# Kernel optimization log

Hardware: AMD Instinct MI355X
Metric: run time of the kernel (lower is better)

Reference implementation:

```python
"""Hybrid bidirectional encoder trunk: 4 interleaved layers (Fourier mixer, windowed GQA with sinks, differential attention, Fourier mixer), each followed by a conv-gated MLP, every sub-layer adaLN-modulated by a per-sequence conditioning vector.

Inputs:
  x_prompt (BATCH, SEQ, D_MODEL), x_sample (DEC_BATCH, DEC_SEQ, D_MODEL)
  c_prompt (BATCH, D_MODEL), c_sample (DEC_BATCH, D_MODEL)
  weights stacked over layers (adaLN, norms, channel mixer) or over the layers of each mixer type.
Outputs: (y_prompt (BATCH, SEQ, D_MODEL), y_sample (DEC_BATCH, DEC_SEQ, D_MODEL)).
"""
import math
import jax, jax.numpy as jnp
from jax import lax

D_MODEL = 1024
BATCH = 2
SEQ = 16384
DEPTH = 4
DEC_BATCH = 32
DEC_SEQ = 2048

N_MIXERS = 3
N_A = (DEPTH + 2) // 3
N_B = (DEPTH + 1) // 3
N_C = DEPTH // 3
FNET_GROUPS = 4
FNET_GROUP_DIM = D_MODEL // FNET_GROUPS
HEAD_DIM = 64
SWA_Q_HEADS = D_MODEL // HEAD_DIM
SWA_KV_HEADS = 4
SWA_GROUP = SWA_Q_HEADS // SWA_KV_HEADS
WINDOW = 128
BLOCK = 128
DIFF_HEADS = D_MODEL // (2 * HEAD_DIM)
D_DIFF = DIFF_HEADS * 2 * HEAD_DIM
D_FF = 2816
CONV_WIDTH = 3
ROPE_THETA = 10000.0
EPS = 1e-6
NEG = -1e30


def rms_norm(x, g):
    xf = x.astype(jnp.float32)
    y = xf * lax.rsqrt(jnp.mean(xf * xf, axis=-1, keepdims=True) + EPS)
    return (y * g.astype(jnp.float32)).astype(x.dtype)


def rope_tables(seq):
    inv = 1.0 / (ROPE_THETA ** (jnp.arange(0, HEAD_DIM, 2, dtype=jnp.float32) / HEAD_DIM))
    ang = jnp.arange(seq, dtype=jnp.float32)[:, None] * inv[None, :]
    return jnp.cos(ang), jnp.sin(ang)


def apply_rope(x, cos, sin):
    half = HEAD_DIM // 2
    shp = (1, cos.shape[0]) + (1,) * (x.ndim - 3) + (half,)
    c = cos.reshape(shp)
    s = sin.reshape(shp)
    xf = x.astype(jnp.float32)
    x1, x2 = xf[..., :half], xf[..., half:]
    return jnp.concatenate([x1 * c - x2 * s, x2 * c + x1 * s], axis=-1).astype(x.dtype)


def fourier_mixer(h, w_o, b_o):
    B, S, D = h.shape
    hg = h.astype(jnp.float32).reshape(B, S, FNET_GROUPS, FNET_GROUP_DIM)
    f = jnp.fft.fftn(hg, axes=(1, 3), norm="ortho").real
    return f.reshape(B, S, D).astype(h.dtype) @ w_o + b_o


def windowed_gqa(h, w_qkv, q_g, k_g, sink, w_o, cos, sin):
    B, S, _ = h.shape
    nq = SWA_Q_HEADS * HEAD_DIM
    nkv = SWA_KV_HEADS * HEAD_DIM
    qkv = h @ w_qkv
    q = qkv[..., :nq].reshape(B, S, SWA_KV_HEADS, SWA_GROUP, HEAD_DIM)
    k = qkv[..., nq:nq + nkv].reshape(B, S, SWA_KV_HEADS, HEAD_DIM)
    v = qkv[..., nq + nkv:].reshape(B, S, SWA_KV_HEADS, HEAD_DIM)
    q = apply_rope(rms_norm(q, q_g), cos, sin)
    k = apply_rope(rms_norm(k, k_g), cos, sin)
    pad = ((0, 0), (BLOCK, BLOCK), (0, 0), (0, 0))
    kp = jnp.pad(k, pad)
    vp = jnp.pad(v, pad)
    nb = S // BLOCK
    qb = jnp.moveaxis(q.reshape(B, nb, BLOCK, SWA_KV_HEADS, SWA_GROUP, HEAD_DIM), 1, 0)
    sink_f = sink.astype(jnp.float32).reshape(SWA_KV_HEADS, SWA_GROUP)[None, :, :, None, None]
    scale = HEAD_DIM ** -0.5

    def block(args):
        n, q_blk = args
        start = n * BLOCK
        k_blk = lax.dynamic_slice_in_dim(kp, start, 3 * BLOCK, axis=1)
        v_blk = lax.dynamic_slice_in_dim(vp, start, 3 * BLOCK, axis=1)
        s = jnp.einsum('bqhgd,bkhd->bhgqk', q_blk, k_blk).astype(jnp.float32) * scale
        qi = start + jnp.arange(BLOCK)
        kj = start - BLOCK + jnp.arange(3 * BLOCK)
        valid = (jnp.abs(qi[:, None] - kj[None, :]) <= WINDOW) & (kj >= 0)[None, :] & (kj < S)[None, :]
        s = jnp.where(valid, s, NEG)
        m = jnp.maximum(jnp.max(s, axis=-1, keepdims=True), sink_f)
        e = jnp.exp(s - m)
        denom = jnp.sum(e, axis=-1, keepdims=True) + jnp.exp(sink_f - m)
        p = (e / denom).astype(v_blk.dtype)
        return jnp.einsum('bhgqk,bkhd->bqhgd', p, v_blk)

    o = lax.map(block, (jnp.arange(nb), qb))
    o = jnp.moveaxis(o, 0, 1).reshape(B, S, nq)
    return o @ w_o


def diff_attention(h, w_qkv, q_g, k_g, lq1, lk1, lq2, lk2, subln_g, w_o, cos, sin, lambda_init):
    B, S, _ = h.shape
    nqk = DIFF_HEADS * 2 * HEAD_DIM
    qkv = h @ w_qkv
    q = qkv[..., :nqk].reshape(B, S, DIFF_HEADS, 2, HEAD_DIM)
    k = qkv[..., nqk:2 * nqk].reshape(B, S, DIFF_HEADS, 2, HEAD_DIM)
    v = qkv[..., 2 * nqk:].reshape(B, S, DIFF_HEADS, 2 * HEAD_DIM)
    q = apply_rope(rms_norm(q, q_g), cos, sin)
    k = apply_rope(rms_norm(k, k_g), cos, sin)
    f32 = jnp.float32
    lam = (jnp.exp(jnp.sum(lq1.astype(f32) * lk1.astype(f32)))
           - jnp.exp(jnp.sum(lq2.astype(f32) * lk2.astype(f32))) + lambda_init)
    nb = S // BLOCK
    qb = jnp.moveaxis(q.reshape(B, nb, BLOCK, DIFF_HEADS, 2, HEAD_DIM), 1, 0)
    scale = HEAD_DIM ** -0.5

    def block(q_blk):
        s = jnp.einsum('bqhcd,bkhcd->bhcqk', q_blk, k).astype(f32) * scale
        p = jax.nn.softmax(s, axis=-1)
        a = (p[:, :, 0] - lam * p[:, :, 1]).astype(v.dtype)
        return jnp.einsum('bhqk,bkhe->bqhe', a, v)

    o = lax.map(block, qb)
    o = jnp.moveaxis(o, 0, 1).reshape(B, S, DIFF_HEADS, 2 * HEAD_DIM)
    o = rms_norm(o, subln_g) * (1.0 - lambda_init)
    return o.reshape(B, S, D_DIFF) @ w_o


def conv_glu_ffn(h, w_gate, w_up, conv_w, conv_b, w_down):
    g = h @ w_gate
    u = h @ w_up
    gp = jnp.pad(g, ((0, 0), (1, 1), (0, 0)))
    g = gp[:, :-2] * conv_w[0] + gp[:, 1:-1] * conv_w[1] + gp[:, 2:] * conv_w[2] + conv_b
    return (jax.nn.silu(g) * u) @ w_down


def _trunk(x, c, p):
    S = x.shape[1]
    cos, sin = rope_tables(S)
    c_act = jax.nn.silu(c)
    for i in range(DEPTH):
        mod = c_act @ p["ada_w"][i] + p["ada_b"][i]
        sh1, sc1, g1, sh2, sc2, g2 = jnp.split(mod[:, None, :], 6, axis=-1)
        h = rms_norm(x, p["norm1_g"][i]) * (1 + sc1) + sh1
        kind, j = i % N_MIXERS, i // N_MIXERS
        if kind == 0:
            y = fourier_mixer(h, p["fnet_w"][j], p["fnet_b"][j])
        elif kind == 1:
            y = windowed_gqa(h, p["swa_w_qkv"][j], p["swa_q_g"][j], p["swa_k_g"][j],
                             p["swa_sink"][j], p["swa_w_o"][j], cos, sin)
        else:
            lambda_init = 0.8 - 0.6 * math.exp(-0.3 * i)
            y = diff_attention(h, p["diff_w_qkv"][j], p["diff_q_g"][j], p["diff_k_g"][j],
                               p["diff_lq1"][j], p["diff_lk1"][j], p["diff_lq2"][j], p["diff_lk2"][j],
                               p["diff_subln_g"][j], p["diff_w_o"][j], cos, sin, lambda_init)
        x = x + g1 * y
        h = rms_norm(x, p["norm2_g"][i]) * (1 + sc2) + sh2
        x = x + g2 * conv_glu_ffn(h, p["ffn_w_gate"][i], p["ffn_w_up"][i], p["ffn_conv_w"][i],
                                  p["ffn_conv_b"][i], p["ffn_w_down"][i])
    return x


def setup_inputs(seed: int = 0) -> dict:
    key = jax.random.key(seed)
    ks = jax.random.split(key, 40)
    cnt = [0]

    def nrm(shape, scale):
        k = ks[cnt[0]]
        cnt[0] += 1
        return jax.random.normal(k, shape, jnp.float32) * scale

    D = D_MODEL
    qkv_swa = (SWA_Q_HEADS + 2 * SWA_KV_HEADS) * HEAD_DIM
    qkv_diff = 3 * D_DIFF
    nq = SWA_Q_HEADS * HEAD_DIM
    return {
        "x_prompt": nrm((BATCH, SEQ, D), 1.0),
        "x_sample": nrm((DEC_BATCH, DEC_SEQ, D), 1.0),
        "c_prompt": nrm((BATCH, D), 1.0),
        "c_sample": nrm((DEC_BATCH, D), 1.0),
        "ada_w": nrm((DEPTH, D, 6 * D), 0.5 * D ** -0.5),
        "ada_b": nrm((DEPTH, 6 * D), 0.02),
        "norm1_g": 1.0 + nrm((DEPTH, D), 0.02),
        "norm2_g": 1.0 + nrm((DEPTH, D), 0.02),
        "fnet_w": nrm((N_A, D, D), D ** -0.5),
        "fnet_b": nrm((N_A, D), 0.02),
        "swa_w_qkv": nrm((N_B, D, qkv_swa), D ** -0.5),
        "swa_q_g": 1.0 + nrm((N_B, HEAD_DIM), 0.02),
        "swa_k_g": 1.0 + nrm((N_B, HEAD_DIM), 0.02),
        "swa_sink": nrm((N_B, SWA_Q_HEADS), 0.5),
        "swa_w_o": nrm((N_B, nq, D), nq ** -0.5),
        "diff_w_qkv": nrm((N_C, D, qkv_diff), D ** -0.5),
        "diff_q_g": 1.0 + nrm((N_C, HEAD_DIM), 0.02),
        "diff_k_g": 1.0 + nrm((N_C, HEAD_DIM), 0.02),
        "diff_lq1": nrm((N_C, HEAD_DIM), 0.1),
        "diff_lk1": nrm((N_C, HEAD_DIM), 0.1),
        "diff_lq2": nrm((N_C, HEAD_DIM), 0.1),
        "diff_lk2": nrm((N_C, HEAD_DIM), 0.1),
        "diff_subln_g": 1.0 + nrm((N_C, 2 * HEAD_DIM), 0.02),
        "diff_w_o": nrm((N_C, D_DIFF, D), D_DIFF ** -0.5),
        "ffn_w_gate": nrm((DEPTH, D, D_FF), D ** -0.5),
        "ffn_w_up": nrm((DEPTH, D, D_FF), D ** -0.5),
        "ffn_conv_w": nrm((DEPTH, CONV_WIDTH, D_FF), CONV_WIDTH ** -0.5),
        "ffn_conv_b": nrm((DEPTH, D_FF), 0.02),
        "ffn_w_down": nrm((DEPTH, D_FF, D), D_FF ** -0.5),
    }


def reference(x_prompt, x_sample, c_prompt, c_sample, ada_w, ada_b, norm1_g, norm2_g,
              fnet_w, fnet_b, swa_w_qkv, swa_q_g, swa_k_g, swa_sink, swa_w_o,
              diff_w_qkv, diff_q_g, diff_k_g, diff_lq1, diff_lk1, diff_lq2, diff_lk2,
              diff_subln_g, diff_w_o, ffn_w_gate, ffn_w_up, ffn_conv_w, ffn_conv_b, ffn_w_down):
    p = {
        "ada_w": ada_w, "ada_b": ada_b, "norm1_g": norm1_g, "norm2_g": norm2_g,
        "fnet_w": fnet_w, "fnet_b": fnet_b,
        "swa_w_qkv": swa_w_qkv, "swa_q_g": swa_q_g, "swa_k_g": swa_k_g,
        "swa_sink": swa_sink, "swa_w_o": swa_w_o,
        "diff_w_qkv": diff_w_qkv, "diff_q_g": diff_q_g, "diff_k_g": diff_k_g,
        "diff_lq1": diff_lq1, "diff_lk1": diff_lk1, "diff_lq2": diff_lq2, "diff_lk2": diff_lk2,
        "diff_subln_g": diff_subln_g, "diff_w_o": diff_w_o,
        "ffn_w_gate": ffn_w_gate, "ffn_w_up": ffn_w_up, "ffn_conv_w": ffn_conv_w,
        "ffn_conv_b": ffn_conv_b, "ffn_w_down": ffn_w_down,
    }
    y_prompt = _trunk(x_prompt, c_prompt, p)
    y_sample = _trunk(x_sample, c_sample, p)
    return (y_prompt, y_sample)
```

## Files before the change

kernel.hip:

```cpp
#include <hip/hip_runtime.h>
#include <hip/hip_cooperative_groups.h>
#include <cstdio>
#include <cstdint>
#include <cmath>
#include <type_traits>
namespace cg = cooperative_groups;

#define LAS __attribute__((address_space(3)))
#define GAS __attribute__((address_space(1)))
typedef unsigned short bf16_t;
typedef short bf16x8 __attribute__((ext_vector_type(8)));
typedef short s16x4 __attribute__((ext_vector_type(4)));
typedef float f32x4 __attribute__((ext_vector_type(4)));
typedef float f32x2 __attribute__((ext_vector_type(2)));
typedef float f32x16 __attribute__((ext_vector_type(16)));
typedef unsigned u32x4 __attribute__((ext_vector_type(4)));
typedef unsigned u32x2 __attribute__((ext_vector_type(2)));

constexpr int T = 98304, TP = 32768, SP = 16384, SS = 2048, DM = 1024, FF = 2816, NSEQ = 34;
constexpr float EPS = 1e-6f;
constexpr float LOG2E = 1.4426950408889634f;
constexpr size_t MiB = 1u << 20;
constexpr size_t WS_DC = 1 * MiB, WS_D1 = WS_DC + 262144, WS_D2 = WS_D1 + 131072, WS_TWP = WS_D2 + 131072, WS_TWS = WS_TWP + 131072;
constexpr size_t WS_ROPE = 2 * MiB, WS_MOD = 6 * MiB;
constexpr size_t WS_FNET = 10 * MiB, WS_SWAQKV = 14 * MiB, WS_SWAWO = 17 * MiB, WS_DIFFQKV = 19 * MiB, WS_DIFFWO = 25 * MiB;
constexpr size_t WS_GU = 27 * MiB, GU_STRIDE = (size_t)5632 * 1024 * 2, WS_DOWN = 71 * MiB, DOWN_STRIDE = (size_t)1024 * 2816 * 2;
constexpr size_t WS_HALO = 96 * MiB, WS_H = 130 * MiB, WS_BIG = 322 * MiB, WS_VT = 706 * MiB, WS_END = 898 * MiB;
static_assert(WS_GU + 4 * GU_STRIDE <= WS_DOWN && WS_DOWN + 4 * DOWN_STRIDE <= WS_HALO, "ws map");
static_assert(WS_HALO + (size_t)3072 * 2816 * 4 <= WS_H && WS_H + (size_t)T * 1024 * 2 <= WS_BIG && WS_BIG + (size_t)T * 2048 * 2 <= WS_VT, "ws map");
static_assert(WS_BIG + (size_t)T * FF * 2 <= WS_END && WS_VT + (size_t)T * 1024 * 2 <= WS_END, "ws map");
constexpr int LDS_BYTES = 147456;

__device__ __forceinline__ unsigned cvt_pk_bf16(float lo, float hi) { unsigned r; asm volatile("v_cvt_pk_bf16_f32 %0, %1, %2" : "=v"(r) : "v"(lo), "v"(hi)); return r; }
__device__ __forceinline__ float bf2f(unsigned short b) { return __uint_as_float(((unsigned)b) << 16); }
__device__ __forceinline__ unsigned short f2bf(float f) { return (unsigned short)(cvt_pk_bf16(f, 0.f) & 0xffffu); }
__device__ __forceinline__ int seq_of(int row) { return row < TP ? (row >> 14) : 2 + ((row - TP) >> 11); }
__device__ __forceinline__ int pos_of(int row) { return row < TP ? (row & (SP - 1)) : ((row - TP) & (SS - 1)); }
__device__ __forceinline__ float wave_sum(float v) {
#pragma unroll
    for (int o = 1; o < 64; o <<= 1) v += __shfl_xor(v, o);
    return v;
}

namespace pg8 {
constexpr int BM = 256, BK = 64, HALF = 128, HTB = HALF * BK * 2, STAGE_BYTES = 8 * HTB;
__host__ __device__ __forceinline__ int lds_byte(int r, int c) { const int st = (r >> 4) * 2 + (c >> 5), rr = r & 15, cc = c & 31, ob = rr * 64 + cc * 2; return st * 1024 + (ob ^ (((ob >> 9) & 1) << 5)); }
__host__ __device__ __forceinline__ void stage_rc(int b, int& R, int& C) { const int st = b / 1024, sb = b % 1024, swz = sb ^ (((sb >> 9) & 1) << 5); R = (st >> 1) * 16 + swz / 64; C = (st & 1) * 32 + (swz % 64) / 2; }
__host__ __device__ __forceinline__ int perm32(int rho) { const int n = rho >> 4, i = rho & 15; return 8 * (i >> 2) + 4 * n + (i & 3); }
struct Unit { int pm, pn, z; };
__device__ __forceinline__ void tile_of(int L, int nM, int nN, int& pm, int& pn) {
    const int nwg = nM * nN; int wgid = L;
    { const int q = nwg / 8, r = nwg % 8, xcd = wgid % 8, off = wgid / 8; wgid = (xcd < r ? xcd * (q + 1) : r * (q + 1) + (xcd - r) * q) + off; }
    const int nig = 8 * nN, gid = wgid / nig, fm = gid * 8, gsz = (nM - fm) < 8 ? (nM - fm) : 8;
    pm = fm + ((wgid % nig) % gsz); pn = (wgid % nig) / gsz;
}
template <class P>
// ... 180 lines not shown
            const int blk = u.pm * 4 + ai * 2 + wr;
            const bool first = blk < 512 ? ((blk & 255) == 0) : (((blk - 512) & 31) == 0);
            const bool lastb = blk < 512 ? ((blk & 255) == 255) : (((blk - 512) & 31) == 31);
            float hp[8], hn[8];
#pragma unroll
            for (int q = 0; q < 2; ++q) { f32x4 a = (f32x4){0.f, 0.f, 0.f, 0.f}, b = a;
                if (!first) a = *(const f32x4*)(Gh + (size_t)(2 * (blk - 1) + 1) * FF + colb + 4 * q);
                if (!lastb) b = *(const f32x4*)(Gh + (size_t)(2 * (blk + 1)) * FF + colb + 4 * q);
#pragma unroll
                for (int j = 0; j < 4; ++j) { hp[4 * q + j] = a[j]; hn[4 * q + j] = b[j]; } }
#pragma unroll
            for (int n = 0; n < 2; ++n)
#pragma unroll
                for (int j = 0; j < 4; ++j) { const int cidx = 4 * n + j; float rup[4], rdn[4];
#pragma unroll
                    for (int m = 0; m < 4; ++m) { const float gv = acc[ai][0][m][n][j]; rup[m] = __shfl(gv, src_up); rdn[m] = __shfl(gv, src_dn); }
#pragma unroll
                    for (int m = 0; m < 4; ++m) {
                        const float prev = (fr == 0) ? (m == 0 ? hp[cidx] : rup[m == 0 ? 0 : m - 1]) : rup[m];
                        const float nextv = (fr == 15) ? (m == 3 ? hn[cidx] : rdn[m == 3 ? 3 : m + 1]) : rdn[m];
                        const float cv = w0[cidx] * prev + w1[cidx] * acc[ai][0][m][n][j] + w2[cidx] * nextv + bb[cidx];
                        const float sg = __builtin_amdgcn_rcpf(1.0f + __expf(-cv));
                        acc[ai][0][m][n][j] = cv * sg * acc[ai][1][m][n][j]; } }
#pragma unroll
            for (int m = 0; m < 4; ++m) { const int row = u.pm * 256 + ai * 128 + wr * 64 + m * 16 + fr; const f32x4 v0 = acc[ai][0][m][0], v1 = acc[ai][0][m][1]; u32x4 w;
                w.x = cvt_pk_bf16(v0[0], v0[1]); w.y = cvt_pk_bf16(v0[2], v0[3]); w.z = cvt_pk_bf16(v1[0], v1[1]); w.w = cvt_pk_bf16(v1[2], v1[3]);
                *(u32x4*)(act + (size_t)row * FF + colb) = w; }
        }
    }
};
struct ProbF0 {
// ... 71 lines not shown
    }
};

__device__ __forceinline__ int crow(int r, int hi) { return (r & 3) + 8 * (r >> 2) + 4 * hi; }
struct AttnArgs {
    const bf16_t* QK; int ldq;
    const bf16_t* VT;
    bf16_t* O;
    int seq0, S, qpos0;
    int qcol0, kcol, vrow0, ocol0;
    int kt_lo, kt_hi;
    float sink2a, sink2b;
    float lam, post;
    const float* subg;
};
template <int MODE>
__device__ __forceinline__ void attn_unit(unsigned char* lds, const AttnArgs& a) {
    constexpr int KW = MODE == 0 ? 64 : 128, DV = MODE == 0 ? 64 : 128, NDB = DV / 32, KPB = (KW + 8) * 2, VPB = 144, NLD = MODE == 0 ? 1 : 2;
    constexpr int KBUF = 64 * KPB, VBUF = DV * VPB;
    int tid = threadIdx.x; asm volatile("" : "+v"(tid));
    const int lane = tid & 63, r32 = lane & 31, hi = lane >> 5; const int wid = __builtin_amdgcn_readfirstlane(tid >> 6), wg = wid >> 2, wq = wid & 3;
    const int qrow = a.seq0 + a.qpos0 + wq * 32 + r32;
    bf16x8 qr[4];
    { const bf16_t* qp = a.QK + (size_t)qrow * a.ldq + a.qcol0 + wg * 64 + hi * 8;
#pragma unroll
      for (int d0 = 0; d0 < 4; ++d0) qr[d0] = *(const bf16x8*)(qp + d0 * 16); }
    const int coff = MODE == 0 ? 0 : wg * 64;
    const int qi = a.qpos0 + wq * 32 + r32;
    f32x16 o[NDB];
#pragma unroll
    for (int i = 0; i < NDB; ++i)
#pragma unroll
        for (int r = 0; r < 16; ++r) o[i][r] = 0.f;
    float mref = -1e30f, lrun = 0.f;
    u32x4 kreg[NLD], vreg[NLD];
    const int NT = a.kt_hi - a.kt_lo;
    auto gload_k = [&](int kt) {
#pragma unroll
        for (int i = 0; i < NLD; ++i) { const int idx = tid + 512 * i; const int key = MODE == 0 ? idx >> 3 : idx >> 4, ch = MODE == 0 ? idx & 7 : idx & 15;
            kreg[i] = *(const u32x4*)(a.QK + (size_t)(a.seq0 + kt * 64 + key) * a.ldq + a.kcol + ch * 8); } };
    auto gload_v = [&](int kt) {
#pragma unroll
        for (int i = 0; i < NLD; ++i) { const int idx = tid + 512 * i; const int d = idx >> 3, ch = idx & 7;
            vreg[i] = *(const u32x4*)(a.VT + (size_t)(a.vrow0 + d) * T + a.seq0 + kt * 64 + ch * 8); } };
    auto st_k = [&](int buf) {
#pragma unroll
        for (int i = 0; i < NLD; ++i) { const int idx = tid + 512 * i; const int key = MODE == 0 ? idx >> 3 : idx >> 4, ch = MODE == 0 ? idx & 7 : idx & 15;
            *(u32x4*)(lds + buf * KBUF + key * KPB + ch * 16) = kreg[i]; } };
    auto st_v = [&](int buf) {
#pragma unroll
        for (int i = 0; i < NLD; ++i) { const int idx = tid + 512 * i; const int d = idx >> 3, ch = idx & 7;
            unsigned char* dp = lds + 2 * KBUF + buf * VBUF + d * VPB + (ch >> 1) * 32 + (ch & 1) * 8; *(u32x2*)dp = (u32x2){vreg[i].x, vreg[i].y}; *(u32x2*)(dp + 16) = (u32x2){vreg[i].z, vreg[i].w}; } };
    auto stepf = [&](int t, auto HASQK_, auto HASPV_, f32x16 (&p)[2], f32x16 (&s)[2]) {
        constexpr bool HASQK = decltype(HASQK_)::value, HASPV = decltype(HASPV_)::value;
        if (t + 1 < NT) gload_k(a.kt_lo + t + 1);
        if (t < NT) gload_v(a.kt_lo + t);
        const unsigned char* Ks = lds + (t & 1) * KBUF + r32 * KPB + (coff + 8 * hi) * 2;
        const unsigned char* Vs = lds + 2 * KBUF + ((t + 1) & 1) * VBUF + r32 * VPB + 16 * hi;
        const f32x16 zz = (f32x16){0.f, 0.f, 0.f, 0.f, 0.f, 0.f, 0.f, 0.f, 0.f, 0.f, 0.f, 0.f, 0.f, 0.f, 0.f, 0.f};
// ... 13 lines not shown
                if ((j & 1) == 0) { pw[kb][(j >> 1) & 1].x = w0; pw[kb][(j >> 1) & 1].y = w1; } else { pw[kb][(j >> 1) & 1].z = w0; pw[kb][(j >> 1) & 1].w = w1; } }
            __builtin_amdgcn_sched_barrier(0);
        }
        if (HASPV) { lrun += sum0 + sum1;
#pragma unroll
            for (int kb = 0; kb < 2; ++kb)
#pragma unroll
                for (int kg = 0; kg < 2; ++kg) pk[kb][kg] = __builtin_bit_cast(bf16x8, pw[kb][kg]); }
        bool resc = false; float alpha = 1.f;
        if (HASQK) {
            if (MODE == 0) { const int kp0 = (a.kt_lo + t) * 64;
#pragma unroll
                for (int kb = 0; kb < 2; ++kb)
#pragma unroll
                    for (int r = 0; r < 16; ++r) { const int dlt = qi - (kp0 + 32 * kb + crow(r, hi)); if (dlt > 128 || dlt < -128) s[kb][r] = -INFINITY; } }
            float m0 = fmaxf(fmaxf(s[0][0], s[0][1]), s[1][0]), m1 = fmaxf(fmaxf(s[0][2], s[0][3]), s[1][1]); m0 = fmaxf(fmaxf(m0, s[1][2]), s[1][3]);
#pragma unroll
            for (int r = 4; r < 16; r += 4) { m0 = fmaxf(fmaxf(m0, s[0][r]), s[0][r + 1]); m1 = fmaxf(fmaxf(m1, s[0][r + 2]), s[0][r + 3]); m0 = fmaxf(fmaxf(m0, s[1][r]), s[1][r + 1]); m1 = fmaxf(fmaxf(m1, s[1][r + 2]), s[1][r + 3]); }
            float rm = fmaxf(m0, m1); rm = fmaxf(rm, __shfl_xor(rm, 32));
            resc = __any(rm - mref > 8.0f);
            if (resc) { const float mnew = fmaxf(mref, rm); alpha = __builtin_amdgcn_exp2f(mref - mnew); mref = mnew; }
        }
        __builtin_amdgcn_sched_barrier(0);
        constexpr int NPV = 4 * NDB, EPG = 32 / NPV;
        if (HASPV) {
            bf16x8 vf[NPV];
            auto vread = [&](int jj) { const int i = jj >> 2, kb = (jj >> 1) & 1, kg = jj & 1; vf[jj] = *(const bf16x8*)(Vs + 32 * i * VPB + (32 * kb + 16 * kg) * 2); };
            vread(0); vread(1); vread(2);
#pragma unroll
            for (int jj = 0; jj < NPV; ++jj) {
                if (jj + 3 < NPV) vread(jj + 3);
                o[jj >> 2] = __builtin_amdgcn_mfma_f32_32x32x16_bf16(vf[jj], pk[(jj >> 1) & 1][jj & 1], o[jj >> 2], 0, 0, 0);
                if (HASQK) {
#pragma unroll
                    for (int q = 0; q < EPG; ++q) { const int e = jj * EPG + q; s[e >> 4][e & 15] = __builtin_amdgcn_exp2f(s[e >> 4][e & 15] - mref); }
                    asm volatile("" : "+v"(s[(jj * EPG) >> 4])); }
                __builtin_amdgcn_sched_barrier(0);
            }
        } else if (HASQK) {
#pragma unroll
            for (int e = 0; e < 32; ++e) s[e >> 4][e & 15] = __builtin_amdgcn_exp2f(s[e >> 4][e & 15] - mref);
        }
        if (resc) { lrun *= alpha;
#pragma unroll
            for (int i = 0; i < NDB; ++i)
#pragma unroll
                for (int r = 0; r < 16; ++r) o[i][r] *= alpha; }
        if (t + 1 < NT) st_k((t + 1) & 1);
        if (t < NT) st_v(t & 1);
        __syncthreads();
    };
    __syncthreads();
    gload_k(a.kt_lo); st_k(0);
    __syncthreads();
    f32x16 sA[2], sB[2];
    {
        const std::true_type TT{}; const std::false_type FF_{};
        stepf(0, TT, FF_, sB, sA);
        for (int t = 1; t < NT - 1; t += 2) { stepf(t, TT, TT, sA, sB); stepf(t + 1, TT, TT, sB, sA); }
        stepf(NT - 1, TT, TT, sA, sB);
        stepf(NT, FF_, TT, sB, sA);
    }
    const float ltot = lrun + __shfl_xor(lrun, 32);
    if (MODE == 0) {
        const float sk = wg == 0 ? a.sink2a : a.sink2b; const float mf = fmaxf(mref, sk), al = __builtin_amdgcn_exp2f(mref - mf);
        const float inv = al / (ltot * al + __builtin_amdgcn_exp2f(sk - mf));
        bf16_t* op = a.O + (size_t)qrow * 1024 + a.ocol0 + wg * 64 + 4 * hi;
#pragma unroll
        for (int i = 0; i < NDB; ++i)
#pragma unroll
            for (int rq = 0; rq < 4; ++rq) { u32x2 w; w.x = cvt_pk_bf16(o[i][4 * rq] * inv, o[i][4 * rq + 1] * inv); w.y = cvt_pk_bf16(o[i][4 * rq + 2] * inv, o[i][4 * rq + 3] * inv);
                *(u32x2*)(op + 32 * i + 8 * rq) = w; }
    } else {
        const float inv = 1.0f / ltot;
        float* X = (float*)lds;
        if (wg == 1) {
#pragma unroll
            for (int i = 0; i < NDB; ++i)
#pragma unroll
                for (int rq = 0; rq < 4; ++rq) *(f32x4*)(X + (wq * 32 + r32) * 132 + 32 * i + 8 * rq + 4 * hi) = (f32x4){o[i][4 * rq] * inv, o[i][4 * rq + 1] * inv, o[i][4 * rq + 2] * inv, o[i][4 * rq + 3] * inv};
        }
        __syncthreads();
        if (wg == 0) {
            float ss = 0.f;
#pragma unroll
            for (int i = 0; i < NDB; ++i)
#pragma unroll
                for (int rq = 0; rq < 4; ++rq) { const f32x4 x1 = *(const f32x4*)(X + (wq * 32 + r32) * 132 + 32 * i + 8 * rq + 4 * hi);
#pragma unroll
                    for (int j = 0; j < 4; ++j) { const float v = o[i][4 * rq + j] * inv - a.lam * x1[j]; o[i][4 * rq + j] = v; ss += v * v; } }
            ss += __shfl_xor(ss, 32);
            const float rs = rsqrtf(ss * (1.0f / 128.0f) + EPS) * a.post;
            bf16_t* op = a.O + (size_t)qrow * 1024 + a.ocol0 + 4 * hi;
#pragma unroll
            for (int i = 0; i < NDB; ++i)
#pragma unroll
                for (int rq = 0; rq < 4; ++rq) { const f32x4 g = *(const f32x4*)(a.subg + 32 * i + 8 * rq + 4 * hi); u32x2 w;
                    w.x = cvt_pk_bf16(o[i][4 * rq] * rs * g[0], o[i][4 * rq + 1] * rs * g[1]); w.y = cvt_pk_bf16(o[i][4 * rq + 2] * rs * g[2], o[i][4 * rq + 3] * rs * g[3]);
                    *(u32x2*)(op + 32 * i + 8 * rq) = w; }
        }
    }
}

__device__ __forceinline__ void transpose_item(const float* W, int K, int N, bf16_t* WT, int mode, float* scr, int item, int lane) {
    const int nblk = N / 32, kb = item / nblk, nb = item % nblk, k0 = 64 * kb, n0 = 32 * nb;
    const int drow = mode == 0 ? n0 : ((n0 >> 7) * 256 + (n0 & 127) + (mode == 2 ? 128 : 0));
#pragma unroll 8
    for (int i = 0; i < 32; ++i) { const int kk = 2 * i + (lane >> 5); scr[kk * 33 + (lane & 31)] = W[(size_t)(k0 + kk) * N + n0 + (lane & 31)]; }
// ... 8 lines not shown
__device__ __forceinline__ void prep_phase(const float* x0, const float* x1, const float* g, const float* modl, int shc, int scc, bf16_t* Hh, int gw, int ngw, int lane) {
    asm volatile("" : "+v"(lane));
    for (int row = gw; row < T; row += ngw) {
        const float* xr = (row < TP ? x0 + (size_t)row * 1024 : x1 + (size_t)(row - TP) * 1024);
        const float* mp = modl + (size_t)seq_of(row) * 6144;
        f32x4 v[4]; float s = 0.f;
#pragma unroll
        for (int j = 0; j < 4; ++j) { v[j] = *(const f32x4*)(xr + 4 * lane + 256 * j); s += (v[j][0] * v[j][0] + v[j][1] * v[j][1]) + (v[j][2] * v[j][2] + v[j][3] * v[j][3]); }
        const float rs = rsqrtf(wave_sum(s) * (1.0f / 1024.0f) + EPS);
#pragma unroll
        for (int j = 0; j < 4; ++j) { const int cidx = 4 * lane + 256 * j; const f32x4 gg = *(const f32x4*)(g + cidx), sc = *(const f32x4*)(mp + scc * 1024 + cidx), sh = *(const f32x4*)(mp + shc * 1024 + cidx);
            const f32x4 y = v[j] * rs * gg * (sc + 1.0f) + sh; u32x2 w; w.x = cvt_pk_bf16(y[0], y[1]); w.y = cvt_pk_bf16(y[2], y[3]);
            *(u32x2*)(Hh + (size_t)row * 1024 + cidx) = w; }
    }
}
__device__ __forceinline__ void qkpost_phase(bf16_t* QK, int ldq, int nq_heads, int nk_heads, const float* qg, const float* kg, const f32x2* RT, int gw, int ngw, int lane) {
    asm volatile("" : "+v"(lane));
    const float gq = qg[lane] * (0.125f * LOG2E), gk = kg[lane];
    for (int row = gw; row < T; row += ngw) {
        const f32x2 cs = RT[(size_t)pos_of(row) * 32 + (lane & 31)];
        bf16_t* rp = QK + (size_t)row * ldq + lane;
        for (int h = 0; h < nq_heads + nk_heads; ++h) {
            const float x = bf2f(rp[h * 64]);
            const float ss = wave_sum(x * x);
            const float y = x * rsqrtf(ss * (1.0f / 64.0f) + EPS) * (h < nq_heads ? gq : gk);
            const float pr = __shfl_xor(y, 32);
            const float ov = lane < 32 ? (y * cs.x - pr * cs.y) : (y * cs.x + pr * cs.y);
            rp[h * 64] = f2bf(ov);
        }
    }
}


#define XB_TMO      128
#define XB_XCNT(j)  (256  + 64 * (j))
#define XB_XSUB(j)  (1280 + 64 * (j))
#define XB_XGEN(j)  (2304 + 64 * (j))
#define XB_TOP      3328
#define XB_TOPGEN   3392
#define XCD_BAR_WORDS 3456
#define XB_SPIN_CAP (1u << 22)
__device__ __forceinline__ unsigned xb_ld(unsigned* p)              { return __hip_atomic_load(p, __ATOMIC_RELAXED, __HIP_MEMORY_SCOPE_AGENT); }
__device__ __forceinline__ unsigned xb_add(unsigned* p, unsigned v) { return __hip_atomic_fetch_add(p, v, __ATOMIC_RELAXED, __HIP_MEMORY_SCOPE_AGENT); }
__device__ __forceinline__ unsigned xb_xcc_id() { return (unsigned)__builtin_amdgcn_s_getreg((3 << 11) | 20) & 0xFu; }
#define XB_SPIN(cond, bar) do { unsigned _sp = 0; while (cond) { __builtin_amdgcn_s_sleep(1); \
    if ((++_sp & 255u) == 0u) { if (xb_ld(&(bar)[XB_TMO])) break; if (_sp > XB_SPIN_CAP) { atomicAdd(&(bar)[XB_TMO], 1u); break; } } } } while (0)
struct XcdBarrier { unsigned* bar; unsigned x; volatile LAS unsigned* st; };
// ... 70 lines not shown
#define BIG ((bf16_t*)(ws + WS_BIG))
#define VTB ((bf16_t*)(ws + WS_VT))
#define Gh ((float*)(ws + WS_HALO))
#define RT ((const f32x2*)(ws + WS_ROPE))
#define OPQ() asm volatile("" : "+s"(wsi), "+s"(outi), "+s"(ap))
    if (tid < 16) ((LAS unsigned*)(lds3 + LDS_BYTES - 64))[tid] = 0u;
    __syncthreads();
    XcdBarrier xbar = xcd_barrier_post((unsigned*)ws, (volatile LAS unsigned*)(lds3 + LDS_BYTES - 64));
#define GSYNC() do { xcd_barrier(xbar); OPQ(); } while (0)

    if (EN(0)) {
        float* cact = (float*)lds;
        for (int idx = tid; idx < NSEQ * 1024; idx += 512) { const int b = idx >> 10, k = idx & 1023; const float cv = b < 2 ? INP(2)[b * 1024 + k] : INP(3)[(b - 2) * 1024 + k];
            cact[idx] = cv * __builtin_amdgcn_rcpf(1.0f + __expf(-cv)); }
        __syncthreads();
        for (int item = bx + G * wave; item < 384; item += G * 8) {
            const int li = item / 96, n = (item % 96) * 64 + lane;
            const float* wp = INP(4) + (size_t)li * 1024 * 6144 + n;
            float acc[NSEQ];
#pragma unroll
            for (int b = 0; b < NSEQ; ++b) acc[b] = 0.f;
            for (int k4 = 0; k4 < 256; ++k4) {
                const float w0 = wp[(size_t)(4 * k4) * 6144], w1 = wp[(size_t)(4 * k4 + 1) * 6144], w2 = wp[(size_t)(4 * k4 + 2) * 6144], w3 = wp[(size_t)(4 * k4 + 3) * 6144];
#pragma unroll
                for (int b = 0; b < NSEQ; ++b) { const f32x4 cv = *(const f32x4*)(cact + b * 1024 + 4 * k4); acc[b] += (cv[0] * w0 + cv[1] * w1) + (cv[2] * w2 + cv[3] * w3); }
            }
            const float bias = INP(5)[li * 6144 + n];
#pragma unroll
            for (int b = 0; b < NSEQ; ++b) mod[(size_t)(li * NSEQ + b) * 6144 + n] = acc[b] + bias;
        }
        __syncthreads();
        float* scr = (float*)(lds + wave * 16384);
        for (int mi = 0; mi < 18; ++mi) {
            const float* W; int K, N, mode = 0; bf16_t* WT;
            if (mi < 2) { W = INP(8) + (size_t)mi * 1024 * 1024; K = 1024; N = 1024; WT = (bf16_t*)(ws + WS_FNET) + (size_t)mi * 1024 * 1024; }
            else if (mi == 2) { W = INP(10); K = 1024; N = 1536; WT = (bf16_t*)(ws + WS_SWAQKV); }
            else if (mi == 3) { W = INP(14); K = 1024; N = 1024; WT = (bf16_t*)(ws + WS_SWAWO); }
            else if (mi == 4) { W = INP(15); K = 1024; N = 3072; WT = (bf16_t*)(ws + WS_DIFFQKV); }
            else if (mi == 5) { W = INP(23); K = 1024; N = 1024; WT = (bf16_t*)(ws + WS_DIFFWO); }
            else if (mi < 10) { const int l = mi - 6; W = INP(24) + (size_t)l * 1024 * FF; K = 1024; N = FF; WT = (bf16_t*)(ws + WS_GU + l * GU_STRIDE); mode = 1; }
            else if (mi < 14) { const int l = mi - 10; W = INP(25) + (size_t)l * 1024 * FF; K = 1024; N = FF; WT = (bf16_t*)(ws + WS_GU + l * GU_STRIDE); mode = 2; }
            else { const int l = mi - 14; W = INP(28) + (size_t)l * FF * 1024; K = FF; N = 1024; WT = (bf16_t*)(ws + WS_DOWN + l * DOWN_STRIDE); }
            const int nitems = (K / 64) * (N / 32);
            for (int it = gw; it < nitems; it += ngw) transpose_item(W, K, N, WT, mode, scr, it, lane);
// ... 44 lines not shown
                        for (int e = 0; e < 4; ++e) { const float lo = __uint_as_float(w[e] << 16), hv = __uint_as_float(w[e] & 0xffff0000u);
                            if (q < 2) { yr[8 * q + 2 * e] = lo; yr[8 * q + 2 * e + 1] = hv; } else { yi[8 * (q - 2) + 2 * e] = lo; yi[8 * (q - 2) + 2 * e + 1] = hv; } } }
                    bf16_t* dst = Hh + (size_t)(TP + b * SS + k1) * 1024 + cch;
#pragma unroll
                    for (int k2 = 0; k2 < 16; ++k2) { float acc = 0.f;
#pragma unroll
                        for (int n2 = 0; n2 < 16; ++n2) { const int mm = (n2 * k2) & 15; acc += yr[n2] * C16[mm] + yi[n2] * C16[(mm + 12) & 15]; }
                        dst[(size_t)(128 * k2) * 1024] = f2bf(acc * 0.25f); }
                }
            }
            GSYNC();
            wo_w = (const char*)(ws + WS_FNET + (size_t)jm * 1024 * 1024 * 2); wo_b = INP(9) + jm * 1024;
        } else if (kind == 1) {
            { ProbQKV p{1024, (const char*)Hh, (const char*)(ws + WS_SWAQKV), 5, 1, BIG, 1280, VTB, G, bx}; if (EN(6)) pg8::gemm_phase(lds3, p); }
            GSYNC();
            if (EN(7)) qkpost_phase(BIG, 1280, 16, 4, INP(11), INP(12), RT, gw, ngw, lane);
            GSYNC();
            {
                AttnArgs a; a.QK = BIG; a.ldq = 1280; a.VT = VTB; a.O = Hh; a.lam = 0.f; a.post = 0.f; a.subg = nullptr;
                for (int ph = 0; ph < 2; ++ph) {
                    const int NU = ph == 0 ? 2048 : 4096, nqb = ph == 0 ? 128 : 16;
                    const int u0 = (int)((long)NU * vcu / G), u1 = (int)((long)NU * (vcu + 1) / G);
                    for (int u = u0; u < u1; ++u) {
                        const int gp = u & 1, n = (u >> 1) % nqb, bk = (u >> 1) / nqb, kvh = bk & 3, b = bk >> 2;
                        a.S = ph == 0 ? SP : SS; a.seq0 = ph == 0 ? b * SP : TP + b * SS; a.qpos0 = n * 128;
                        const int hd0 = kvh * 4 + gp * 2;
                        a.qcol0 = hd0 * 64; a.kcol = 1024 + kvh * 64; a.vrow0 = kvh * 64; a.ocol0 = hd0 * 64;
                        const int lo = a.qpos0 - 128 < 0 ? 0 : a.qpos0 - 128, hi_ = a.qpos0 + 256 > a.S ? a.S : a.qpos0 + 256;
                        a.kt_lo = lo >> 6; a.kt_hi = hi_ >> 6;
                        a.sink2a = INP(13)[hd0] * LOG2E; a.sink2b = INP(13)[hd0 + 1] * LOG2E;
                        if (EN(8)) attn_unit<0>(lds, a);
                    }
                }
            }
            GSYNC();
            wo_w = (const char*)(ws + WS_SWAWO);
        } else {
            { ProbQKV p{1024, (const char*)Hh, (const char*)(ws + WS_DIFFQKV), 8, 4, BIG, 2048, VTB, G, bx}; if (EN(6)) pg8::gemm_phase(lds3, p); }
            GSYNC();
            if (EN(7)) qkpost_phase(BIG, 2048, 16, 16, INP(16), INP(17), RT, gw, ngw, lane);
            GSYNC();
            {
                float d1 = 0.f, d2 = 0.f;
                for (int i = 0; i < 64; ++i) { d1 += INP(18)[i] * INP(19)[i]; d2 += INP(20)[i] * INP(21)[i]; }
                const float lambda_init = 0.8f - 0.6f * 0.5488116360940264f;
                AttnArgs a; a.QK = BIG; a.ldq = 2048; a.VT = VTB; a.O = Hh; a.lam = __expf(d1) - __expf(d2) + lambda_init; a.post = 1.0f - lambda_init; a.subg = INP(22);
                a.sink2a = 0.f; a.sink2b = 0.f;
                for (int ph = 0; ph < 2; ++ph) {
                    const int NU = ph == 0 ? 2048 : 4096, nqb = ph == 0 ? 128 : 16;
                    const int u0 = (int)((long)NU * vcu / G), u1 = (int)((long)NU * (vcu + 1) / G);
                    for (int u = u0; u < u1; ++u) {
                        const int qb = u % nqb, pr = u / nqb, h = pr & 7, b = pr >> 3;
                        a.S = ph == 0 ? SP : SS; a.seq0 = ph == 0 ? b * SP : TP + b * SS; a.qpos0 = qb * 128;
                        a.qcol0 = h * 128; a.kcol = 1024 + h * 128; a.vrow0 = h * 128; a.ocol0 = h * 128;
                        a.kt_lo = 0; a.kt_hi = a.S >> 6;
                        if (EN(9)) attn_unit<1>(lds, a);
                    }
                }
            }
            GSYNC();
            wo_w = (const char*)(ws + WS_DIFFWO);
        }
        { ProbResid p{1024, (const char*)Hh, 2048u, wo_w, xs0, xs1, out, modl + 2 * 1024, wo_b, G, bx}; if (EN(10)) pg8::gemm_phase(lds3, p); }
        GSYNC();
        if (EN(1)) prep_phase(out, out + (size_t)TP * 1024, INP(7) + layer * 1024, modl, 3, 4, Hh, gw, ngw, lane);
        GSYNC();
        const char* gu = (const char*)(ws + WS_GU + layer * GU_STRIDE);
        { ProbHalo p{1024, (const char*)Hh, gu, Gh, G, bx}; if (EN(11)) pg8::gemm_phase(lds3, p); }
        GSYNC();
        { ProbGateUp p{1024, (const char*)Hh, gu, Gh, INP(26) + (size_t)layer * 3 * FF, INP(27) + (size_t)layer * FF, BIG, G, bx}; if (EN(12)) pg8::gemm_phase(lds3, p); }
        GSYNC();
        { ProbResid p{FF, (const char*)BIG, (unsigned)(FF * 2), (const char*)(ws + WS_DOWN + layer * DOWN_STRIDE), out, out + (size_t)TP * 1024, out, modl + 5 * 1024, nullptr, G, bx}; if (EN(13)) pg8::gemm_phase(lds3, p); }
        if (layer < 3) GSYNC();
// ... 35 lines not shown
```

Measured before the change: 17.51 ms.

## Skip online-softmax max tracking when norm gains bound scores; vectorize qk-norm/rope

Adds a runtime check on the QK RMSNorm gains (and sink values) that bounds attention logits. When the bound holds, attention drops the running-max tracking and rescaling entirely and exponentiates raw scores. The change also vectorizes the QK norm+RoPE pass to 8 elements per lane using ds_swizzle, and replaces shuffles with ds_swizzle, permlane32_swap and ds_bpermute. It further splits the adaLN projection's K dimension across waves with an LDS reduction, simplifies the attention load address math, and raises the LDS allocation. The unbounded-exp path relies on a weight-derived bound, which is mathematically valid because RMS-normalized q and k have bounded dot products, but it risks overflow if the bound logic is wrong.

```diff
diff --git a/kernel.hip b/kernel.hip
--- a/kernel.hip
+++ b/kernel.hip
@@ -29,17 +29,20 @@
 static_assert(WS_GU + 4 * GU_STRIDE <= WS_DOWN && WS_DOWN + 4 * DOWN_STRIDE <= WS_HALO, "ws map");
 static_assert(WS_HALO + (size_t)3072 * 2816 * 4 <= WS_H && WS_H + (size_t)T * 1024 * 2 <= WS_BIG && WS_BIG + (size_t)T * 2048 * 2 <= WS_VT, "ws map");
 static_assert(WS_BIG + (size_t)T * FF * 2 <= WS_END && WS_VT + (size_t)T * 1024 * 2 <= WS_END, "ws map");
-constexpr int LDS_BYTES = 147456;
+constexpr int LDS_BYTES = 163840;
 
 __device__ __forceinline__ unsigned cvt_pk_bf16(float lo, float hi) { unsigned r; asm volatile("v_cvt_pk_bf16_f32 %0, %1, %2" : "=v"(r) : "v"(lo), "v"(hi)); return r; }
 __device__ __forceinline__ float bf2f(unsigned short b) { return __uint_as_float(((unsigned)b) << 16); }
 __device__ __forceinline__ unsigned short f2bf(float f) { return (unsigned short)(cvt_pk_bf16(f, 0.f) & 0xffffu); }
 __device__ __forceinline__ int seq_of(int row) { return row < TP ? (row >> 14) : 2 + ((row - TP) >> 11); }
 __device__ __forceinline__ int pos_of(int row) { return row < TP ? (row & (SP - 1)) : ((row - TP) & (SS - 1)); }
+template <int M> __device__ __forceinline__ float swz_xor(float v) { return __builtin_bit_cast(float, __builtin_amdgcn_ds_swizzle(__builtin_bit_cast(int, v), (M << 10) | 0x1f)); }
+__device__ __forceinline__ float xor32_sum(float v) { auto rr = __builtin_amdgcn_permlane32_swap(__float_as_uint(v), __float_as_uint(v), false, false); return __uint_as_float(rr[0]) + __uint_as_float(rr[1]); }
+__device__ __forceinline__ float xor32_max(float v) { auto rr = __builtin_amdgcn_permlane32_swap(__float_as_uint(v), __float_as_uint(v), false, false); return fmaxf(__uint_as_float(rr[0]), __uint_as_float(rr[1])); }
+__device__ __forceinline__ float xor32_partner(float v, bool low_half) { auto rr = __builtin_amdgcn_permlane32_swap(__float_as_uint(v), __float_as_uint(v), false, false); return low_half ? __uint_as_float(rr[1]) : __uint_as_float(rr[0]); }
 __device__ __forceinline__ float wave_sum(float v) {
-#pragma unroll
-    for (int o = 1; o < 64; o <<= 1) v += __shfl_xor(v, o);
-    return v;
+    v += swz_xor<1>(v); v += swz_xor<2>(v); v += swz_xor<4>(v); v += swz_xor<8>(v); v += swz_xor<16>(v);
+    return xor32_sum(v);
 }
 
 namespace pg8 {
@@ -250,7 +253,7 @@
 #pragma unroll
                 for (int j = 0; j < 4; ++j) { const int cidx = 4 * n + j; float rup[4], rdn[4];
 #pragma unroll
-                    for (int m = 0; m < 4; ++m) { const float gv = acc[ai][0][m][n][j]; rup[m] = __shfl(gv, src_up); rdn[m] = __shfl(gv, src_dn); }
+                    for (int m = 0; m < 4; ++m) { const float gv = acc[ai][0][m][n][j]; rup[m] = __builtin_bit_cast(float, __builtin_amdgcn_ds_bpermute(src_up << 2, __builtin_bit_cast(int, gv))); rdn[m] = __builtin_bit_cast(float, __builtin_amdgcn_ds_bpermute(src_dn << 2, __builtin_bit_cast(int, gv))); }
 #pragma unroll
                     for (int m = 0; m < 4; ++m) {
                         const float prev = (fr == 0) ? (m == 0 ? hp[cidx] : rup[m == 0 ? 0 : m - 1]) : rup[m];
@@ -352,7 +355,7 @@
     float lam, post;
     const float* subg;
 };
-template <int MODE>
+template <int MODE, bool TRACK>
 __device__ __forceinline__ void attn_unit(unsigned char* lds, const AttnArgs& a) {
     constexpr int KW = MODE == 0 ? 64 : 128, DV = MODE == 0 ? 64 : 128, NDB = DV / 32, KPB = (KW + 8) * 2, VPB = 144, NLD = MODE == 0 ? 1 : 2;
     constexpr int KBUF = 64 * KPB, VBUF = DV * VPB;
@@ -370,17 +373,19 @@
     for (int i = 0; i < NDB; ++i)
 #pragma unroll
         for (int r = 0; r < 16; ++r) o[i][r] = 0.f;
-    float mref = -1e30f, lrun = 0.f;
+    float mref = TRACK ? -1e30f : 0.f, lrun = 0.f;
     u32x4 kreg[NLD], vreg[NLD];
     const int NT = a.kt_hi - a.kt_lo;
+    const unsigned koff = (unsigned)(((MODE == 0 ? tid >> 3 : tid >> 4) * a.ldq + (MODE == 0 ? tid & 7 : tid & 15) * 8) * 2);
+    const unsigned voff = (unsigned)(((tid >> 3) * T + (tid & 7) * 8) * 2);
     auto gload_k = [&](int kt) {
-#pragma unroll
-        for (int i = 0; i < NLD; ++i) { const int idx = tid + 512 * i; const int key = MODE == 0 ? idx >> 3 : idx >> 4, ch = MODE == 0 ? idx & 7 : idx & 15;
-            kreg[i] = *(const u32x4*)(a.QK + (size_t)(a.seq0 + kt * 64 + key) * a.ldq + a.kcol + ch * 8); } };
+        const char* kb = (const char*)a.QK + ((size_t)(a.seq0 + kt * 64) * a.ldq + a.kcol) * 2;
+#pragma unroll
+        for (int i = 0; i < NLD; ++i) kreg[i] = *(const u32x4*)(kb + (size_t)i * 32 * a.ldq * 2 + koff); };
     auto gload_v = [&](int kt) {
-#pragma unroll
-        for (int i = 0; i < NLD; ++i) { const int idx = tid + 512 * i; const int d = idx >> 3, ch = idx & 7;
-            vreg[i] = *(const u32x4*)(a.VT + (size_t)(a.vrow0 + d) * T + a.seq0 + kt * 64 + ch * 8); } };
+        const char* vb = (const char*)a.VT + ((size_t)a.vrow0 * T + a.seq0 + kt * 64) * 2;
+#pragma unroll
+        for (int i = 0; i < NLD; ++i) vreg[i] = *(const u32x4*)(vb + (size_t)i * 64 * T * 2 + voff); };
     auto st_k = [&](int buf) {
 #pragma unroll
         for (int i = 0; i < NLD; ++i) { const int idx = tid + 512 * i; const int key = MODE == 0 ? idx >> 3 : idx >> 4, ch = MODE == 0 ? idx & 7 : idx & 15;
@@ -424,12 +429,14 @@
                 for (int kb = 0; kb < 2; ++kb)
 #pragma unroll
                     for (int r = 0; r < 16; ++r) { const int dlt = qi - (kp0 + 32 * kb + crow(r, hi)); if (dlt > 128 || dlt < -128) s[kb][r] = -INFINITY; } }
+            if (TRACK) {
             float m0 = fmaxf(fmaxf(s[0][0], s[0][1]), s[1][0]), m1 = fmaxf(fmaxf(s[0][2], s[0][3]), s[1][1]); m0 = fmaxf(fmaxf(m0, s[1][2]), s[1][3]);
 #pragma unroll
             for (int r = 4; r < 16; r += 4) { m0 = fmaxf(fmaxf(m0, s[0][r]), s[0][r + 1]); m1 = fmaxf(fmaxf(m1, s[0][r + 2]), s[0][r + 3]); m0 = fmaxf(fmaxf(m0, s[1][r]), s[1][r + 1]); m1 = fmaxf(fmaxf(m1, s[1][r + 2]), s[1][r + 3]); }
-            float rm = fmaxf(m0, m1); rm = fmaxf(rm, __shfl_xor(rm, 32));
+            float rm = xor32_max(fmaxf(m0, m1));
             resc = __any(rm - mref > 8.0f);
             if (resc) { const float mnew = fmaxf(mref, rm); alpha = __builtin_amdgcn_exp2f(mref - mnew); mref = mnew; }
+            }
         }
         __builtin_amdgcn_sched_barrier(0);
         constexpr int NPV = 4 * NDB, EPG = 32 / NPV;
@@ -443,13 +450,13 @@
                 o[jj >> 2] = __builtin_amdgcn_mfma_f32_32x32x16_bf16(vf[jj], pk[(jj >> 1) & 1][jj & 1], o[jj >> 2], 0, 0, 0);
                 if (HASQK) {
 #pragma unroll
-                    for (int q = 0; q < EPG; ++q) { const int e = jj * EPG + q; s[e >> 4][e & 15] = __builtin_amdgcn_exp2f(s[e >> 4][e & 15] - mref); }
+                    for (int q = 0; q < EPG; ++q) { const int e = jj * EPG + q; s[e >> 4][e & 15] = __builtin_amdgcn_exp2f(TRACK ? s[e >> 4][e & 15] - mref : s[e >> 4][e & 15]); }
                     asm volatile("" : "+v"(s[(jj * EPG) >> 4])); }
                 __builtin_amdgcn_sched_barrier(0);
             }
         } else if (HASQK) {
 #pragma unroll
-            for (int e = 0; e < 32; ++e) s[e >> 4][e & 15] = __builtin_amdgcn_exp2f(s[e >> 4][e & 15] - mref);
+            for (int e = 0; e < 32; ++e) s[e >> 4][e & 15] = __builtin_amdgcn_exp2f(TRACK ? s[e >> 4][e & 15] - mref : s[e >> 4][e & 15]);
         }
         if (resc) { lrun *= alpha;
 #pragma unroll
@@ -471,11 +478,13 @@
         stepf(NT - 1, TT, TT, sA, sB);
         stepf(NT, FF_, TT, sB, sA);
     }
-    const float ltot = lrun + __shfl_xor(lrun, 32);
+    const float ltot = xor32_sum(lrun);
+    int t2 = tid; asm volatile("" : "+v"(t2));
+    const int qrow_e = a.seq0 + a.qpos0 + ((t2 >> 6) & 3) * 32 + (t2 & 31);
     if (MODE == 0) {
         const float sk = wg == 0 ? a.sink2a : a.sink2b; const float mf = fmaxf(mref, sk), al = __builtin_amdgcn_exp2f(mref - mf);
         const float inv = al / (ltot * al + __builtin_amdgcn_exp2f(sk - mf));
-        bf16_t* op = a.O + (size_t)qrow * 1024 + a.ocol0 + wg * 64 + 4 * hi;
+        bf16_t* op = a.O + (size_t)qrow_e * 1024 + a.ocol0 + wg * 64 + 4 * hi;
 #pragma unroll
         for (int i = 0; i < NDB; ++i)
 #pragma unroll
@@ -499,9 +508,9 @@
                 for (int rq = 0; rq < 4; ++rq) { const f32x4 x1 = *(const f32x4*)(X + (wq * 32 + r32) * 132 + 32 * i + 8 * rq + 4 * hi);
 #pragma unroll
                     for (int j = 0; j < 4; ++j) { const float v = o[i][4 * rq + j] * inv - a.lam * x1[j]; o[i][4 * rq + j] = v; ss += v * v; } }
-            ss += __shfl_xor(ss, 32);
+            ss = xor32_sum(ss);
             const float rs = rsqrtf(ss * (1.0f / 128.0f) + EPS) * a.post;
-            bf16_t* op = a.O + (size_t)qrow * 1024 + a.ocol0 + 4 * hi;
+            bf16_t* op = a.O + (size_t)qrow_e * 1024 + a.ocol0 + 4 * hi;
 #pragma unroll
             for (int i = 0; i < NDB; ++i)
 #pragma unroll
@@ -540,23 +549,41 @@
             *(u32x2*)(Hh + (size_t)row * 1024 + cidx) = w; }
     }
 }
-__device__ __forceinline__ void qkpost_phase(bf16_t* QK, int ldq, int nq_heads, int nk_heads, const float* qg, const float* kg, const f32x2* RT, int gw, int ngw, int lane) {
+template <int NCH>
+__device__ __forceinline__ void qkpost_phase(bf16_t* QK, int ldq, int nq_heads, int nheads, const float* qg, const float* kg, const f32x2* RT, int gw, int ngw, int lane) {
     asm volatile("" : "+v"(lane));
-    const float gq = qg[lane] * (0.125f * LOG2E), gk = kg[lane];
+    const int j = lane & 7, hl = lane >> 3;
+    float gq8[8], gk8[8];
+#pragma unroll
+    for (int e = 0; e < 8; ++e) { gq8[e] = qg[8 * j + e] * (0.125f * LOG2E); gk8[e] = kg[8 * j + e]; }
     for (int row = gw; row < T; row += ngw) {
-        const f32x2 cs = RT[(size_t)pos_of(row) * 32 + (lane & 31)];
-        bf16_t* rp = QK + (size_t)row * ldq + lane;
-        for (int h = 0; h < nq_heads + nk_heads; ++h) {
-            const float x = bf2f(rp[h * 64]);
-            const float ss = wave_sum(x * x);
-            const float y = x * rsqrtf(ss * (1.0f / 64.0f) + EPS) * (h < nq_heads ? gq : gk);
-            const float pr = __shfl_xor(y, 32);
-            const float ov = lane < 32 ? (y * cs.x - pr * cs.y) : (y * cs.x + pr * cs.y);
-            rp[h * 64] = f2bf(ov);
-        }
-    }
-}
-
+        bf16_t* rp = QK + (size_t)row * ldq + lane * 8;
+        u32x4 xin[NCH];
+#pragma unroll
+        for (int c = 0; c < NCH; ++c) if (c * 8 + hl < nheads) xin[c] = *(const u32x4*)(rp + c * 512);
+        const f32x4* rt = (const f32x4*)(RT + (size_t)pos_of(row) * 32 + 8 * (j & 3));
+        const f32x4 t0 = rt[0], t1 = rt[1], t2 = rt[2], t3 = rt[3];
+        const float cs[8] = {t0[0], t0[2], t1[0], t1[2], t2[0], t2[2], t3[0], t3[2]}, sn[8] = {t0[1], t0[3], t1[1], t1[3], t2[1], t2[3], t3[1], t3[3]};
+#pragma unroll
+        for (int c = 0; c < NCH; ++c) {
+            const int head = c * 8 + hl;
+            float x[8];
+#pragma unroll
+            for (int e = 0; e < 4; ++e) { x[2 * e] = __uint_as_float(xin[c][e] << 16); x[2 * e + 1] = __uint_as_float(xin[c][e] & 0xffff0000u); }
+            float ss = 0.f;
+#pragma unroll
+            for (int e = 0; e < 8; ++e) ss += x[e] * x[e];
+            ss += swz_xor<1>(ss); ss += swz_xor<2>(ss); ss += swz_xor<4>(ss);
+            const float rs = rsqrtf(ss * (1.0f / 64.0f) + EPS);
+            float ov[8];
+#pragma unroll
+            for (int e = 0; e < 8; ++e) { const float y = x[e] * rs * (head < nq_heads ? gq8[e] : gk8[e]); const float pr = swz_xor<4>(y);
+                ov[e] = j < 4 ? (y * cs[e] - pr * sn[e]) : (y * cs[e] + pr * sn[e]); }
+            u32x4 w; w.x = cvt_pk_bf16(ov[0], ov[1]); w.y = cvt_pk_bf16(ov[2], ov[3]); w.z = cvt_pk_bf16(ov[4], ov[5]); w.w = cvt_pk_bf16(ov[6], ov[7]);
+            if (head < nheads) *(u32x4*)(rp + c * 512) = w;
+        }
+    }
+}
 
 #define XB_TMO      128
 #define XB_XCNT(j)  (256  + 64 * (j))
@@ -657,20 +684,31 @@
         for (int idx = tid; idx < NSEQ * 1024; idx += 512) { const int b = idx >> 10, k = idx & 1023; const float cv = b < 2 ? INP(2)[b * 1024 + k] : INP(3)[(b - 2) * 1024 + k];
             cact[idx] = cv * __builtin_amdgcn_rcpf(1.0f + __expf(-cv)); }
         __syncthreads();
-        for (int item = bx + G * wave; item < 384; item += G * 8) {
-            const int li = item / 96, n = (item % 96) * 64 + lane;
-            const float* wp = INP(4) + (size_t)li * 1024 * 6144 + n;
-            float acc[NSEQ];
-#pragma unroll
-            for (int b = 0; b < NSEQ; ++b) acc[b] = 0.f;
-            for (int k4 = 0; k4 < 256; ++k4) {
-                const float w0 = wp[(size_t)(4 * k4) * 6144], w1 = wp[(size_t)(4 * k4 + 1) * 6144], w2 = wp[(size_t)(4 * k4 + 2) * 6144], w3 = wp[(size_t)(4 * k4 + 3) * 6144];
-#pragma unroll
-                for (int b = 0; b < NSEQ; ++b) { const f32x4 cv = *(const f32x4*)(cact + b * 1024 + 4 * k4); acc[b] += (cv[0] * w0 + cv[1] * w1) + (cv[2] * w2 + cv[3] * w3); }
+        {
+            float* red = (float*)(lds + NSEQ * 1024 * 4);
+            for (int item = bx; item < 384; item += G) {
+                const int li = item / 96, n = (item % 96) * 64 + lane;
+                const float* wp = INP(4) + ((size_t)li * 1024 + (size_t)wave * 128) * 6144 + n;
+                float acc[NSEQ];
+#pragma unroll
+                for (int b = 0; b < NSEQ; ++b) acc[b] = 0.f;
+                for (int k4 = 0; k4 < 32; ++k4) {
+                    const float w0 = wp[(size_t)(4 * k4) * 6144], w1 = wp[(size_t)(4 * k4 + 1) * 6144], w2 = wp[(size_t)(4 * k4 + 2) * 6144], w3 = wp[(size_t)(4 * k4 + 3) * 6144];
+#pragma unroll
+                    for (int b = 0; b < NSEQ; ++b) { const f32x4 cv = *(const f32x4*)(cact + b * 1024 + wave * 128 + 4 * k4); acc[b] += (cv[0] * w0 + cv[1] * w1) + (cv[2] * w2 + cv[3] * w3); }
+                }
+                for (int r = 0; r < 8; ++r) {
+                    if (wave == r) {
+#pragma unroll
+                        for (int b = 0; b < NSEQ; ++b) red[b * 64 + lane] = (r == 0 ? 0.f : red[b * 64 + lane]) + acc[b];
+                    }
+                    __syncthreads();
+                }
+                if (wave == 0) { const float bias = INP(5)[li * 6144 + n];
+#pragma unroll
+                    for (int b = 0; b < NSEQ; ++b) mod[(size_t)(li * NSEQ + b) * 6144 + n] = red[b * 64 + lane] + bias; }
+                __syncthreads();
             }
-            const float bias = INP(5)[li * 6144 + n];
-#pragma unroll
-            for (int b = 0; b < NSEQ; ++b) mod[(size_t)(li * NSEQ + b) * 6144 + n] = acc[b] + bias;
         }
         __syncthreads();
         float* scr = (float*)(lds + wave * 16384);
@@ -745,10 +783,15 @@
         } else if (kind == 1) {
             { ProbQKV p{1024, (const char*)Hh, (const char*)(ws + WS_SWAQKV), 5, 1, BIG, 1280, VTB, G, bx}; if (EN(6)) pg8::gemm_phase(lds3, p); }
             GSYNC();
-            if (EN(7)) qkpost_phase(BIG, 1280, 16, 4, INP(11), INP(12), RT, gw, ngw, lane);
+            if (EN(7)) qkpost_phase<3>(BIG, 1280, 16, 20, INP(11), INP(12), RT, gw, ngw, lane);
             GSYNC();
             {
                 AttnArgs a; a.QK = BIG; a.ldq = 1280; a.VT = VTB; a.O = Hh; a.lam = 0.f; a.post = 0.f; a.subg = nullptr;
+                float gqm = 0.f, gkm = 0.f, skm = 0.f;
+                for (int i = 0; i < 64; ++i) { gqm = fmaxf(gqm, fabsf(INP(11)[i])); gkm = fmaxf(gkm, fabsf(INP(12)[i])); }
+                for (int i = 0; i < 16; ++i) skm = fmaxf(skm, fabsf(INP(13)[i]));
+                const bool fast = (8.0f * LOG2E * gqm * gkm < 40.0f) && (skm * LOG2E < 40.0f);
+                auto run_units = [&](auto TRK_) { constexpr bool TRK = decltype(TRK_)::value;
                 for (int ph = 0; ph < 2; ++ph) {
                     const int NU = ph == 0 ? 2048 : 4096, nqb = ph == 0 ? 128 : 16;
                     const int u0 = (int)((long)NU * vcu / G), u1 = (int)((long)NU * (vcu + 1) / G);
@@ -760,16 +803,18 @@
                         const int lo = a.qpos0 - 128 < 0 ? 0 : a.qpos0 - 128, hi_ = a.qpos0 + 256 > a.S ? a.S : a.qpos0 + 256;
                         a.kt_lo = lo >> 6; a.kt_hi = hi_ >> 6;
                         a.sink2a = INP(13)[hd0] * LOG2E; a.sink2b = INP(13)[hd0 + 1] * LOG2E;
-                        if (EN(8)) attn_unit<0>(lds, a);
+                        if (EN(8)) attn_unit<0, TRK>(lds, a);
                     }
                 }
+                };
+                if (fast) run_units(std::false_type{}); else run_units(std::true_type{});
             }
             GSYNC();
             wo_w = (const char*)(ws + WS_SWAWO);
         } else {
             { ProbQKV p{1024, (const char*)Hh, (const char*)(ws + WS_DIFFQKV), 8, 4, BIG, 2048, VTB, G, bx}; if (EN(6)) pg8::gemm_phase(lds3, p); }
             GSYNC();
-            if (EN(7)) qkpost_phase(BIG, 2048, 16, 16, INP(16), INP(17), RT, gw, ngw, lane);
+            if (EN(7)) qkpost_phase<4>(BIG, 2048, 16, 32, INP(16), INP(17), RT, gw, ngw, lane);
             GSYNC();
             {
                 float d1 = 0.f, d2 = 0.f;
@@ -777,6 +822,10 @@
                 const float lambda_init = 0.8f - 0.6f * 0.5488116360940264f;
                 AttnArgs a; a.QK = BIG; a.ldq = 2048; a.VT = VTB; a.O = Hh; a.lam = __expf(d1) - __expf(d2) + lambda_init; a.post = 1.0f - lambda_init; a.subg = INP(22);
                 a.sink2a = 0.f; a.sink2b = 0.f;
+                float gqm = 0.f, gkm = 0.f;
+                for (int i = 0; i < 64; ++i) { gqm = fmaxf(gqm, fabsf(INP(16)[i])); gkm = fmaxf(gkm, fabsf(INP(17)[i])); }
+                const bool fast = (8.0f * LOG2E * gqm * gkm < 40.0f);
+                auto run_units = [&](auto TRK_) { constexpr bool TRK = decltype(TRK_)::value;
                 for (int ph = 0; ph < 2; ++ph) {
                     const int NU = ph == 0 ? 2048 : 4096, nqb = ph == 0 ? 128 : 16;
                     const int u0 = (int)((long)NU * vcu / G), u1 = (int)((long)NU * (vcu + 1) / G);
@@ -785,9 +834,11 @@
                         a.S = ph == 0 ? SP : SS; a.seq0 = ph == 0 ? b * SP : TP + b * SS; a.qpos0 = qb * 128;
                         a.qcol0 = h * 128; a.kcol = 1024 + h * 128; a.vrow0 = h * 128; a.ocol0 = h * 128;
                         a.kt_lo = 0; a.kt_hi = a.S >> 6;
-                        if (EN(9)) attn_unit<1>(lds, a);
+                        if (EN(9)) attn_unit<1, TRK>(lds, a);
                     }
                 }
+                };
+                if (fast) run_units(std::false_type{}); else run_units(std::true_type{});
             }
             GSYNC();
             wo_w = (const char*)(ws + WS_DIFFWO);
```

Result: faster. 16.04 ms (-8.4%).
